# Kernel tuning notes

Hardware: AMD Instinct MI355X
Metric: run time of the kernel (lower is better)

Reference implementation:

```python
import jax
import jax.numpy as jnp
from jax import lax
import numpy as np

D_MODEL = 2048
BATCH = 4
SEQ = 8192
DEPTH = 2

GRID_W = 64
CTX_LEN = 256
HEAD_DIM = 128
MIX_WIDTH = D_MODEL
NA_WIDTH = MIX_WIDTH // 4
POOL_WIDTH = MIX_WIDTH // 4
WA_WIDTH = MIX_WIDTH - NA_WIDTH - POOL_WIDTH
NA_HEADS = NA_WIDTH // HEAD_DIM
NA_WIN_H = 8
NA_WIN_W = 16
POOL_WINDOWS = (2, 4, 8, 16)
POOL_GROUPS = len(POOL_WINDOWS)
POOL_GROUP_DIM = POOL_WIDTH // POOL_GROUPS
WA_Q_HEADS = WA_WIDTH // HEAD_DIM
WA_KV_HEADS = WA_Q_HEADS // 4
WA_KV_WIDTH = WA_KV_HEADS * HEAD_DIM
WA_WINDOW = 128
WA_BLOCK = 128
IN_WIDTH = 3 * NA_WIDTH + POOL_WIDTH + WA_WIDTH + 2 * WA_KV_WIDTH
D_FF = 256 * ((8 * D_MODEL // 3 + 255) // 256)
N_MOD = 9
MACARON_WEIGHT = 0.5
ROPE_BASE = 10000.0
ROPE_AXIS_DIM = HEAD_DIM // 2
RMS_EPS = 1e-6
NEG_INF = -1e30


def rms_norm(x, g):
    xf = x.astype(jnp.float32)
    y = xf * lax.rsqrt(jnp.mean(jnp.square(xf), axis=-1, keepdims=True) + RMS_EPS)
    return (y * g.astype(jnp.float32)).astype(x.dtype)


def heads(t, n):
    return t.reshape(t.shape[0], t.shape[1], n, HEAD_DIM)


def half_ffn(x, shift, scale, gate, norm_g, wi, wo):
    h = rms_norm(x, norm_g) * (1 + scale) + shift
    a, b = jnp.split(h @ wi, 2, axis=-1)
    return x + MACARON_WEIGHT * gate * ((jax.nn.silu(a) * b) @ wo)


def split_projection(p):
    sizes = [NA_WIDTH, NA_WIDTH, NA_WIDTH, POOL_WIDTH, WA_WIDTH, WA_KV_WIDTH, WA_KV_WIDTH]
    offsets = [int(o) for o in np.cumsum(sizes)[:-1]]
    return jnp.split(p, offsets, axis=-1)


def axial_rope_tables(n):
    t = jnp.arange(n, dtype=jnp.int32)
    row = (t // GRID_W).astype(jnp.float32)
    col = (t % GRID_W).astype(jnp.float32)
    inv_freq = ROPE_BASE ** (-jnp.arange(0, ROPE_AXIS_DIM, 2, dtype=jnp.float32) / ROPE_AXIS_DIM)
    ang_r = row[:, None] * inv_freq[None, :]
    ang_c = col[:, None] * inv_freq[None, :]
    return (jnp.cos(ang_r), jnp.sin(ang_r), jnp.cos(ang_c), jnp.sin(ang_c))


def rotate(x, cos, sin):
    x1, x2 = jnp.split(x, 2, axis=-1)
    cos = cos[None, :, None, :]
    sin = sin[None, :, None, :]
    return jnp.concatenate([x1 * cos - x2 * sin, x2 * cos + x1 * sin], axis=-1)


def apply_axial_rope(x, tables):
    cos_r, sin_r, cos_c, sin_c = tables
    xr, xc = jnp.split(x.astype(jnp.float32), 2, axis=-1)
    return jnp.concatenate([rotate(xr, cos_r, sin_r), rotate(xc, cos_c, sin_c)], axis=-1).astype(x.dtype)


def context_attention(q, k, v, sink):
    B, C, Hq, d = q.shape
    Hk = k.shape[2]
    G = Hq // Hk
    qg = q.reshape(B, C, Hk, G, d)
    s = jnp.einsum('bqkgd,bckd->bkgqc', qg, k, preferred_element_type=jnp.float32) * (HEAD_DIM ** -0.5)
    if sink is not None:
        s_sink = jnp.broadcast_to(sink.astype(jnp.float32).reshape(1, Hk, G, 1, 1), s.shape[:-1] + (1,))
        s = jnp.concatenate([s, s_sink], axis=-1)
    p = jax.nn.softmax(s, axis=-1)[..., :C].astype(v.dtype)
    return jnp.einsum('bkgqc,bckd->bqkgd', p, v).reshape(B, C, Hq * d)


def neighbourhood_attention(q, k, v, kc, vc, rpb):
    B, S, H, d = q.shape
    rows = S // GRID_W
    kh = min(NA_WIN_H, rows)
    kw = NA_WIN_W
    qg = q.reshape(B, rows, GRID_W, H, d)
    kg = k.reshape(B, rows, GRID_W, H, d)
    vg = v.reshape(B, rows, GRID_W, H, d)
    col = jnp.arange(GRID_W)
    c0 = jnp.clip(col - kw // 2, 0, GRID_W - kw)
    col_idx = c0[:, None] + jnp.arange(kw)[None, :]
    col_off = col_idx - col[:, None] + (NA_WIN_W - 1)
    rpb_f = rpb.astype(jnp.float32)
    scale = HEAD_DIM ** -0.5
    n_nb = kh * kw

    def one_row(r):
        r0 = jnp.clip(r - kh // 2, 0, rows - kh)
        q_r = lax.dynamic_index_in_dim(qg, r, axis=1, keepdims=False)
        k_rows = lax.dynamic_slice_in_dim(kg, r0, kh, axis=1)
        v_rows = lax.dynamic_slice_in_dim(vg, r0, kh, axis=1)
        k_nb = k_rows[:, :, col_idx]
        v_nb = v_rows[:, :, col_idx]
        row_off = r0 + jnp.arange(kh) - r + (NA_WIN_H - 1)
        bias = jnp.take(rpb_f, row_off, axis=1)[:, :, col_off]
        bias = jnp.transpose(bias, (0, 2, 1, 3))
        s_nb = jnp.einsum('bqhd,biqjhd->bhqij', q_r, k_nb, preferred_element_type=jnp.float32) * scale + bias[None]
        s_ctx = jnp.einsum('bqhd,bchd->bhqc', q_r, kc, preferred_element_type=jnp.float32) * scale
        s = jnp.concatenate([s_nb.reshape(B, H, GRID_W, n_nb), s_ctx], axis=-1)
        p = jax.nn.softmax(s, axis=-1).astype(v.dtype)
        p_nb = p[..., :n_nb].reshape(B, H, GRID_W, kh, kw)
        p_ctx = p[..., n_nb:]
        return jnp.einsum('bhqij,biqjhd->bqhd', p_nb, v_nb) + jnp.einsum('bhqc,bchd->bqhd', p_ctx, vc)

    out = lax.map(one_row, jnp.arange(rows))
    return jnp.moveaxis(out, 0, 1).reshape(B, S, H * d)


def window_attention(q, k, v, kc, vc, sink):
    B, S, Hq, d = q.shape
    Hk = k.shape[2]
    G = Hq // Hk
    C = kc.shape[1]
    nblk = S // WA_BLOCK
    nloc = 3 * WA_BLOCK
    qb = q.reshape(B, nblk, WA_BLOCK, Hk, G, d)

    def band(t):
        tp = jnp.pad(t, ((0, 0), (WA_BLOCK, WA_BLOCK), (0, 0), (0, 0))).reshape(B, nblk + 2, WA_BLOCK, Hk, d)
        return jnp.concatenate([tp[:, :-2], tp[:, 1:-1], tp[:, 2:]], axis=2)

    kb = band(k)
    vb = band(v)
    j = jnp.arange(nloc)
    p_idx = jnp.arange(WA_BLOCK)
    n_idx = jnp.arange(nblk)
    in_window = jnp.abs(j[None, :] - WA_BLOCK - p_idx[:, None]) <= WA_WINDOW
    key_pos = n_idx[:, None] * WA_BLOCK + j[None, :] - WA_BLOCK
    in_seq = (key_pos >= 0) & (key_pos < S)
    mask = in_window[None, :, :] & in_seq[:, None, :]
    scale = HEAD_DIM ** -0.5
    s_loc = jnp.einsum('bnqkgd,bnskd->bkgnqs', qb, kb, preferred_element_type=jnp.float32) * scale
    s_loc = jnp.where(mask, s_loc, NEG_INF)
    s_ctx = jnp.einsum('bnqkgd,bckd->bkgnqc', qb, kc, preferred_element_type=jnp.float32) * scale
    s_sink = jnp.broadcast_to(sink.astype(jnp.float32).reshape(1, Hk, G, 1, 1, 1), s_loc.shape[:-1] + (1,))
    prob = jax.nn.softmax(jnp.concatenate([s_loc, s_ctx, s_sink], axis=-1), axis=-1).astype(v.dtype)
    out = (jnp.einsum('bkgnqs,bnskd->bnqkgd', prob[..., :nloc], vb)
           + jnp.einsum('bkgnqc,bckd->bnqkgd', prob[..., nloc:nloc + C], vc))
    return out.reshape(B, S, Hq * d)


def multiscale_pool(u, w, scale):
    B, L, C = u.shape
    uf = u.astype(jnp.float32)
    csum = jnp.concatenate([jnp.zeros((B, 1, C), jnp.float32), jnp.cumsum(uf, axis=1)], axis=1)
    t = jnp.arange(L)
    parts = []
    for g, win in enumerate(POOL_WINDOWS):
        lo = jnp.maximum(t - win // 2, 0)
        hi = jnp.minimum(t + win - win // 2 - 1, L - 1)
        sl = slice(g * POOL_GROUP_DIM, (g + 1) * POOL_GROUP_DIM)
        cg = csum[:, :, sl]
        mean = (cg[:, hi + 1] - cg[:, lo]) / (hi - lo + 1).astype(jnp.float32)[None, :, None]
        parts.append(mean - uf[:, :, sl])
    dlt = jnp.stack(parts, axis=2).astype(u.dtype)
    y = jnp.einsum('blgc,gce->blge', dlt, w) * scale.reshape(POOL_GROUPS, POOL_GROUP_DIM)
    return y.reshape(B, L, C)


def setup_inputs(seed: int = 0) -> dict:
    key = jax.random.key(seed)
    ks = jax.random.split(key, 19)
    nrm = jax.random.normal
    L, D, F = DEPTH, D_MODEL, D_FF
    return {
        'x': nrm(ks[0], (BATCH, SEQ, D), jnp.float32),
        'c': nrm(ks[1], (BATCH, D), jnp.float32),
        'ctx': nrm(ks[2], (BATCH, CTX_LEN, D), jnp.float32),
        'c_ctx': nrm(ks[3], (D,), jnp.float32),
        'w_mod': nrm(ks[4], (L, D, N_MOD * D), jnp.float32) * (0.5 * D ** -0.5),
        'b_mod': nrm(ks[5], (L, N_MOD * D), jnp.float32) * 0.01,
        'norm_w': 1.0 + 0.02 * nrm(ks[6], (L, 3, D), jnp.float32),
        'ffn1_wi': nrm(ks[7], (L, D, 2 * F), jnp.float32) * D ** -0.5,
        'ffn1_wo': nrm(ks[8], (L, F, D), jnp.float32) * F ** -0.5,
        'ffn2_wi': nrm(ks[9], (L, D, 2 * F), jnp.float32) * D ** -0.5,
        'ffn2_wo': nrm(ks[10], (L, F, D), jnp.float32) * F ** -0.5,
        'w_in': nrm(ks[11], (L, D, IN_WIDTH), jnp.float32) * D ** -0.5,
        'w_out': nrm(ks[12], (L, MIX_WIDTH, D), jnp.float32) * MIX_WIDTH ** -0.5,
        'na_qk_gain': 1.0 + 0.02 * nrm(ks[13], (L, 2, HEAD_DIM), jnp.float32),
        'na_rpb': 0.02 * nrm(ks[14], (L, NA_HEADS, 2 * NA_WIN_H - 1, 2 * NA_WIN_W - 1), jnp.float32),
        'pool_w': nrm(ks[15], (L, POOL_GROUPS, POOL_GROUP_DIM, POOL_GROUP_DIM), jnp.float32) * POOL_GROUP_DIM ** -0.5,
        'pool_scale': 1.0 + 0.02 * nrm(ks[16], (L, POOL_WIDTH), jnp.float32),
        'wa_qk_gain': 1.0 + 0.02 * nrm(ks[17], (L, 2, HEAD_DIM), jnp.float32),
        'wa_sink': 0.5 * nrm(ks[18], (L, WA_Q_HEADS), jnp.float32),
    }


def reference(x, c, ctx, c_ctx, w_mod, b_mod, norm_w, ffn1_wi, ffn1_wo, ffn2_wi, ffn2_wo,
              w_in, w_out, na_qk_gain, na_rpb, pool_w, pool_scale, wa_qk_gain, wa_sink):
    S = x.shape[1]
    rope = axial_rope_tables(S)
    for l in range(DEPTH):
        last = l == DEPTH - 1
        mx = jnp.split((jax.nn.silu(c) @ w_mod[l] + b_mod[l])[:, None, :], N_MOD, axis=-1)
        mc = jnp.split((jax.nn.silu(c_ctx) @ w_mod[l] + b_mod[l])[None, None, :], N_MOD, axis=-1)

        x = half_ffn(x, mx[0], mx[1], mx[2], norm_w[l, 0], ffn1_wi[l], ffn1_wo[l])
        ctx = half_ffn(ctx, mc[0], mc[1], mc[2], norm_w[l, 0], ffn1_wi[l], ffn1_wo[l])

        hx = rms_norm(x, norm_w[l, 1]) * (1 + mx[4]) + mx[3]
        hc = rms_norm(ctx, norm_w[l, 1]) * (1 + mc[4]) + mc[3]
        nq, nk, nv, u, wq, wk, wv = split_projection(hx @ w_in[l])
        cnq, cnk, cnv, cu, cwq, cwk, cwv = split_projection(hc @ w_in[l])

        na_kc = rms_norm(heads(cnk, NA_HEADS), na_qk_gain[l, 1])
        na_vc = heads(cnv, NA_HEADS)
        wa_kc = rms_norm(heads(cwk, WA_KV_HEADS), wa_qk_gain[l, 1])
        wa_vc = heads(cwv, WA_KV_HEADS)

        a_out = neighbourhood_attention(rms_norm(heads(nq, NA_HEADS), na_qk_gain[l, 0]),
                                        rms_norm(heads(nk, NA_HEADS), na_qk_gain[l, 1]),
                                        heads(nv, NA_HEADS), na_kc, na_vc, na_rpb[l])
        b_out = multiscale_pool(u, pool_w[l], pool_scale[l])
        q_wa = apply_axial_rope(rms_norm(heads(wq, WA_Q_HEADS), wa_qk_gain[l, 0]), rope)
        k_wa = apply_axial_rope(rms_norm(heads(wk, WA_KV_HEADS), wa_qk_gain[l, 1]), rope)
        c_out = window_attention(q_wa, k_wa, heads(wv, WA_KV_HEADS), wa_kc, wa_vc, wa_sink[l])
        x = x + mx[5] * (jnp.concatenate([a_out, b_out, c_out], axis=-1) @ w_out[l])

        if not last:
# ... rest of the reference not shown
```

## Files before the change

kernel.hip:

```cpp
#include <hip/hip_runtime.h>
#include <cstdio>
#include <cstdint>

#ifndef DBG_MASK
#define DBG_MASK 0xFFF
#endif
#ifndef DUPMASK
#define DUPMASK 0
#endif
#ifndef ATT_PIPE2
#define ATT_PIPE2 1
#endif
#ifndef LAYER_UNROLL
#define LAYER_UNROLL 2
#endif
#ifndef MK_SINGLE
#define MK_SINGLE 1
#endif

#define GAS __attribute__((address_space(1)))
#define LAS __attribute__((address_space(3)))
typedef unsigned short bf16_t;
typedef short bf16x8 __attribute__((ext_vector_type(8)));
typedef short s16x4 __attribute__((ext_vector_type(4)));
typedef float f32x4 __attribute__((ext_vector_type(4)));
typedef float f32x16 __attribute__((ext_vector_type(16)));
typedef unsigned u32x4 __attribute__((ext_vector_type(4)));
typedef unsigned u32x2 __attribute__((ext_vector_type(2)));

constexpr int DM = 2048, NBATCH = 4, SEQ = 8192, NCTX = 256, DFF = 5632, INW = 3584, DEPTH = 2, MODW = 9 * DM;
constexpr int ML = NBATCH * SEQ, MC = NBATCH * NCTX, MT = ML + MC;
constexpr float LOG2E = 1.4426950408889634f;
constexpr float QSCALE = 0.088388347648318440f * LOG2E;
constexpr int PC_NQ = 0, PC_NK = 512, PC_NV = 1024, PC_U = 1536, PC_WQ = 2048, PC_WK = 3072, PC_WV = 3328;

constexpr size_t MiB = 1u << 20;
constexpr size_t WS_CTL = 0, CTL_ZERO_BYTES = 1 * MiB;
constexpr size_t WS_MOD = 256 * 1024;
constexpr size_t WS_ROPE = 1 * MiB;
constexpr size_t WS_W = 2 * MiB;
constexpr size_t W_WI1 = 0, W_WO1 = 44 * MiB, W_WIN = 66 * MiB, W_WOUT = 80 * MiB, W_WI2 = 88 * MiB, W_WO2 = 132 * MiB, W_LAYER = 154 * MiB;
constexpr size_t WS_XC = WS_W + 2 * W_LAYER;
constexpr size_t WS_H = WS_XC + 8 * MiB;
constexpr size_t WS_HID = WS_H + 132 * MiB;
constexpr size_t WS_P = WS_HID;
constexpr size_t WS_MIX = WS_HID + 231 * MiB;
constexpr size_t WS_END = WS_HID + 363 * MiB;
static_assert((size_t)MT * DFF * 2 == 363 * MiB && (size_t)MT * INW * 2 == 231 * MiB && (size_t)MT * DM * 2 == 132 * MiB, "ws map");
static_assert(WS_MOD + (size_t)DEPTH * 5 * MODW * 4 <= CTL_ZERO_BYTES, "MOD inside the zeroed region");
constexpr int CW_BAR = 4096;

constexpr int LDS_BYTES = 147456;
constexpr int LDSCTL_OFF = LDS_BYTES - 512;

__device__ __forceinline__ unsigned f2bf(float f) { unsigned u = __builtin_bit_cast(unsigned, f); return (u + 0x7fffu + ((u >> 16) & 1u)) >> 16; }
__device__ __forceinline__ unsigned cvt_pk_bf16(float lo, float hi) { unsigned r; asm volatile("v_cvt_pk_bf16_f32 %0, %1, %2" : "=v"(r) : "v"(lo), "v"(hi)); return r; }
__device__ __forceinline__ float bf2f(unsigned short b) { return __builtin_bit_cast(float, (unsigned)b << 16); }
__device__ __forceinline__ float wave_sum(float v) {
#pragma unroll
    for (int o = 1; o < 64; o <<= 1) v += __shfl_xor(v, o);
    return v;
}
#define LDS_WAIT() asm volatile("s_waitcnt lgkmcnt(0)" ::: "memory")
#define VM_WAIT() asm volatile("s_waitcnt vmcnt(0)" ::: "memory")

namespace pg8 {
constexpr int BM = 256, BK = 64, HALF = 128, HTB = HALF * BK * 2, STAGE_BYTES = 8 * HTB, NXCD = 8, WGM = 8;
__host__ __device__ __forceinline__ int lds_byte(int r, int c) { const int st = (r >> 4) * 2 + (c >> 5), rr = r & 15, cc = c & 31, ob = rr * 64 + cc * 2; return st * 1024 + (ob ^ (((ob >> 9) & 1) << 5)); }
__host__ __device__ __forceinline__ void stage_rc(int b, int& R, int& C) { const int st = b / 1024, sb = b % 1024, swz = sb ^ (((sb >> 9) & 1) << 5); R = (st >> 1) * 16 + swz / 64; C = (st & 1) * 32 + (swz % 64) / 2; }
__host__ __device__ __forceinline__ int perm32(int rho) { const int n = rho >> 4, i = rho & 15; return 8 * (i >> 2) + 4 * n + (i & 3); }
struct Unit { int pm, pn; };
struct Gemm { const bf16_t* A; const bf16_t* Bt; int M, N, K; };
struct StaticOrder {
    int nM, nN, nwg, G, c;
    __host__ __device__ void init(int M, int N, int G_, int c_) { nM = M / BM; nN = N / BM; nwg = nM * nN; G = G_; c = c_; }
    __host__ __device__ bool next(int i, Unit& u) const {
        const long L = (long)i * G + c; if (L >= nwg) return false;
        int wgid = (int)L; { const int q = nwg / NXCD, r = nwg % NXCD, xcd = wgid % NXCD, off = wgid / NXCD; wgid = (xcd < r ? xcd * (q + 1) : r * (q + 1) + (xcd - r) * q) + off; }
        const int nig = WGM * nN, gid = wgid / nig, fm = gid * WGM, gsz = (nM - fm) < WGM ? (nM - fm) : WGM;
        u.pm = fm + ((wgid % nig) % gsz); u.pn = (wgid % nig) / gsz; return true;
    }
    __device__ __forceinline__ void a_ready(const Unit&) const {}
    __device__ __forceinline__ void done(const Unit&) const {}
};

struct EpiBf16 {
    static constexpr bool PERM = true, AFTER_DRAIN = false;
    bf16_t* O; int ldc;
    __device__ __forceinline__ void operator()(const f32x4 (&acc)[2][2][4][2], const Unit& u, int wr, int wc, int fr, int fq) const {
        const int row0 = u.pm * BM + wr * 64 + fr, col0 = u.pn * BM + wc * 32 + 8 * fq;
#pragma unroll
        for (int ai = 0; ai < 2; ++ai)
#pragma unroll
            for (int m = 0; m < 4; ++m) { bf16_t* rowp = O + (size_t)(row0 + ai * HALF + m * 16) * ldc + col0;
#pragma unroll
                for (int bj = 0; bj < 2; ++bj) { const f32x4 v0 = acc[ai][bj][m][0], v1 = acc[ai][bj][m][1];
                    u32x4 w; w.x = cvt_pk_bf16(v0[0], v0[1]); w.y = cvt_pk_bf16(v0[2], v0[3]); w.z = cvt_pk_bf16(v1[0], v1[1]); w.w = cvt_pk_bf16(v1[2], v1[3]);
                    *(u32x4*)(rowp + bj * HALF) = w; } }
    }
};
__device__ __forceinline__ float silu_mul(float a, float b) { return a * b * __builtin_amdgcn_rcpf(1.0f + __builtin_amdgcn_exp2f(-a * LOG2E)); }
struct EpiSwiglu {
    static constexpr bool PERM = true, AFTER_DRAIN = false;
    bf16_t* O;
    __device__ __forceinline__ void operator()(const f32x4 (&acc)[2][2][4][2], const Unit& u, int wr, int wc, int fr, int fq) const {
        const int row0 = u.pm * BM + wr * 64 + fr, col0 = u.pn * HALF + wc * 32 + 8 * fq;
#pragma unroll
        for (int ai = 0; ai < 2; ++ai)
#pragma unroll
            for (int m = 0; m < 4; ++m) { bf16_t* rowp = O + (size_t)(row0 + ai * HALF + m * 16) * DFF + col0;
                const f32x4 a0 = acc[ai][0][m][0], a1 = acc[ai][0][m][1], b0 = acc[ai][1][m][0], b1 = acc[ai][1][m][1];
                u32x4 w; w.x = cvt_pk_bf16(silu_mul(a0[0], b0[0]), silu_mul(a0[1], b0[1])); w.y = cvt_pk_bf16(silu_mul(a0[2], b0[2]), silu_mul(a0[3], b0[3]));
                w.z = cvt_pk_bf16(silu_mul(a1[0], b1[0]), silu_mul(a1[1], b1[1])); w.w = cvt_pk_bf16(silu_mul(a1[2], b1[2]), silu_mul(a1[3], b1[3]));
                *(u32x4*)rowp = w; }
    }
};
struct EpiResid {
    static constexpr bool PERM = false, AFTER_DRAIN = false;
    const float* xin_l; const float* xin_c; float* xout_l; float* xout_c; const float* gate; float gs;
    __device__ __forceinline__ void operator()(const f32x4 (&acc)[2][2][4][2], const Unit& u, int wr, int wc, int fr, int fq) const {
        const bool lat = u.pm < (ML / BM); const int s = lat ? (u.pm >> 5) : 4;
        const float* xi = lat ? xin_l + (size_t)u.pm * BM * DM : xin_c + (size_t)(u.pm - ML / BM) * BM * DM;
        float* xo = lat ? xout_l + (size_t)u.pm * BM * DM : xout_c + (size_t)(u.pm - ML / BM) * BM * DM;
        const int r0 = wr * 64 + fr, col0 = u.pn * BM + wc * 32 + 4 * fq;
        const float* gp = gate + (size_t)s * MODW + col0;
#pragma unroll
        for (int bj = 0; bj < 2; ++bj)
#pragma unroll
            for (int n = 0; n < 2; ++n) { const f32x4 gv = *(const f32x4*)(gp + bj * HALF + n * 16) * gs;
#pragma unroll
                for (int ai = 0; ai < 2; ++ai)
#pragma unroll
                    for (int m = 0; m < 4; ++m) { const size_t off = (size_t)(r0 + ai * HALF + m * 16) * DM + col0 + bj * HALF + n * 16;
                        const f32x4 xv = *(const f32x4*)(xi + off); *(f32x4*)(xo + off) = xv + gv * acc[ai][bj][m][n]; } }
    }
};

template <class Epi, class Sched, bool ALIGN_EPI = false, bool SP2 = false>
__device__ __forceinline__ void gemm_phase(LAS unsigned char* lds, const Gemm g, const Sched& S, const Epi& E) {
    int tid = threadIdx.x; asm volatile("" : "+v"(tid));
    const int wid = __builtin_amdgcn_readfirstlane(tid >> 6), lane = tid & 63, wr = wid >> 2, wc = wid & 3, fr = lane & 15, fq = lane >> 4;
    const int K = g.K, nt = K / BK;
    unsigned voffA[2], voffB[2];
#pragma unroll
    for (int i = 0; i < 2; ++i) { int R, C; stage_rc(tid * 16 + i * 8192, R, C); const int Rb = Epi::PERM ? ((R & ~31) + perm32(R & 31)) : R;
        voffA[i] = (unsigned)(R * K + C) * 2u; voffB[i] = (unsigned)(Rb * K + C) * 2u; }
    const size_t kstep = (size_t)(BK * 2);
    const size_t hstep = (size_t)HALF * K * 2;
    const size_t tstep = 2 * hstep;
    const unsigned ldsw = (unsigned)wid * 1024u;
    const int aoff = lds_byte(wr * 64 + fr, fq * 8), boff = lds_byte(wc * 32 + fr, fq * 8);
#define PG8_SA(b, h) (((b) * 2 + (h)) * HTB)
#define PG8_SB(b, h) ((4 + (b) * 2 + (h)) * HTB)
#define PG8_STAGE(bufoff, gbase, voff) do { _Pragma("unroll") for (int _i = 0; _i < 2; ++_i) \
        __builtin_amdgcn_global_load_lds((const unsigned*)((const char*)(gbase) + (voff)[_i]), (LAS unsigned*)(lds + (bufoff) + ldsw + _i * 8192), 16, 0, 0); } while (0)
#define PG8_LDA(dst, b, h) do { _Pragma("unroll") for (int m = 0; m < 4; ++m) _Pragma("unroll") for (int k = 0; k < 2; ++k) dst[m][k] = *(const LAS bf16x8*)(lds + PG8_SA(b, h) + aoff + m * 2048 + k * 1024); } while (0)
#define PG8_LDB(dst, b, h) do { _Pragma("unroll") for (int n = 0; n < 2; ++n) _Pragma("unroll") for (int k = 0; k < 2; ++k) dst[n][k] = *(const LAS bf16x8*)(lds + PG8_SB(b, h) + boff + n * 2048 + k * 1024); } while (0)
#define PG8_MMA(ai, bj, At, Bt) do { __builtin_amdgcn_s_setprio(1); _Pragma("unroll") for (int m = 0; m < 4; ++m) _Pragma("unroll") for (int n = 0; n < 2; ++n) _Pragma("unroll") for (int k = 0; k < 2; ++k) \
        acc[ai][bj][m][n] = __builtin_amdgcn_mfma_f32_16x16x32_bf16(Bt[n][k], At[m][k], acc[ai][bj][m][n], 0, 0, 0); __builtin_amdgcn_s_setprio(0); } while (0)
#define PG8_WAIT_V(n) asm volatile("s_waitcnt vmcnt(" #n ")" ::: "memory")
#define PG8_WAIT_L(n) asm volatile("s_waitcnt lgkmcnt(" #n ")" ::: "memory")
#define PG8_BAR __builtin_amdgcn_s_barrier()
#define PG8_SCHED __builtin_amdgcn_sched_barrier(0)
    Unit cur, nxt; int ui = 0;
    if (!S.next(0, cur)) return;
    f32x4 acc[2][2][4][2];
#pragma unroll
    for (int a = 0; a < 2; ++a)
#pragma unroll
        for (int b = 0; b < 2; ++b)
#pragma unroll
            for (int m = 0; m < 4; ++m)
#pragma unroll
                for (int n = 0; n < 2; ++n) acc[a][b][m][n] = (f32x4){0.f, 0.f, 0.f, 0.f};
    bf16x8 At[4][2], B0[2][2], B1[2][2];
    const char* cA = (const char*)g.A + (size_t)cur.pm * tstep; const char* cB = (const char*)g.Bt + (size_t)cur.pn * tstep;
    S.a_ready(cur);
    if constexpr (SP2) {
        PG8_STAGE(PG8_SB(0, 0), cB, voffB); PG8_STAGE(PG8_SB(0, 1), cB + hstep, voffB); PG8_STAGE(PG8_SA(0, 0), cA, voffA); PG8_STAGE(PG8_SA(0, 1), cA + hstep, voffA);
        if (wr == 1) PG8_BAR;
        PG8_WAIT_V(2); PG8_BAR;
        PG8_STAGE(PG8_SB(1, 0), cB + kstep, voffB); PG8_STAGE(PG8_SA(1, 0), cA + kstep, voffA); PG8_STAGE(PG8_SB(1, 1), cB + hstep + kstep, voffB);
        PG8_WAIT_V(6); PG8_BAR;
    } else {
        PG8_STAGE(PG8_SB(0, 0), cB, voffB); PG8_STAGE(PG8_SA(0, 0), cA, voffA); PG8_STAGE(PG8_SB(0, 1), cB + hstep, voffB); PG8_STAGE(PG8_SA(0, 1), cA + hstep, voffA);
        if (wr == 1) PG8_BAR;
        PG8_WAIT_V(4); PG8_BAR;
        PG8_STAGE(PG8_SB(1, 0), cB + kstep, voffB); PG8_STAGE(PG8_SA(1, 0), cA + kstep, voffA); PG8_STAGE(PG8_SB(1, 1), cB + hstep + kstep, voffB);
        PG8_WAIT_V(6); PG8_BAR;
    }
    for (;;) {
        const bool has_next = S.next(ui + 1, nxt);
        const char* nA = has_next ? (const char*)g.A + (size_t)nxt.pm * tstep : cA; const char* nB = has_next ? (const char*)g.Bt + (size_t)nxt.pn * tstep : cB;
        for (int t = 0; t < nt; t += 2) {
            const bool last = (t == nt - 2);
            const char* a1 = cA + (size_t)(t + 1) * kstep;
            const char* a2 = last ? nA : cA + (size_t)(t + 2) * kstep; const char* b2 = last ? nB : cB + (size_t)(t + 2) * kstep;
            const char* a3 = a2 + kstep; const char* b3 = b2 + kstep;
            if (last && has_next) S.a_ready(nxt);
            if constexpr (SP2) {
            PG8_LDB(B0, 0, 0); PG8_LDB(B1, 0, 1); PG8_SCHED; PG8_LDA(At, 0, 0); PG8_STAGE(PG8_SA(1, 1), a1 + hstep, voffA);
            PG8_WAIT_V(8); PG8_WAIT_L(0); PG8_BAR; PG8_MMA(0, 0, At, B0); PG8_MMA(0, 1, At, B1); PG8_BAR; PG8_SCHED;
            PG8_LDA(At, 0, 1); PG8_STAGE(PG8_SB(0, 0), b2, voffB); PG8_STAGE(PG8_SB(0, 1), b2 + hstep, voffB); PG8_STAGE(PG8_SA(0, 0), a2, voffA);
            PG8_WAIT_V(8); PG8_WAIT_L(0); PG8_BAR; PG8_MMA(1, 0, At, B0); PG8_MMA(1, 1, At, B1); PG8_BAR; PG8_SCHED;
            PG8_LDB(B0, 1, 0); PG8_LDB(B1, 1, 1); PG8_SCHED; PG8_LDA(At, 1, 0); PG8_STAGE(PG8_SA(0, 1), a2 + hstep, voffA);
            PG8_WAIT_V(8); PG8_WAIT_L(0); PG8_BAR; PG8_MMA(0, 0, At, B0); PG8_MMA(0, 1, At, B1); PG8_BAR; PG8_SCHED;
            PG8_LDA(At, 1, 1); PG8_STAGE(PG8_SB(1, 0), b3, voffB); PG8_STAGE(PG8_SB(1, 1), b3 + hstep, voffB); PG8_STAGE(PG8_SA(1, 0), a3, voffA);
            PG8_WAIT_V(8); PG8_WAIT_L(0); PG8_BAR; PG8_MMA(1, 0, At, B0); PG8_MMA(1, 1, At, B1); PG8_BAR; PG8_SCHED;
            } else {
            PG8_LDB(B0, 0, 0); PG8_SCHED; PG8_LDA(At, 0, 0); PG8_STAGE(PG8_SA(1, 1), a1 + hstep, voffA);
            PG8_WAIT_L(8); PG8_BAR; PG8_WAIT_L(0); PG8_MMA(0, 0, At, B0); PG8_BAR; PG8_SCHED;
            PG8_LDB(B1, 0, 1); PG8_STAGE(PG8_SB(0, 0), b2, voffB);
            PG8_BAR; PG8_WAIT_L(0); PG8_MMA(0, 1, At, B1); PG8_BAR;
            PG8_LDA(At, 0, 1); PG8_STAGE(PG8_SA(0, 0), a2, voffA);
            PG8_BAR; PG8_WAIT_L(0); PG8_MMA(1, 0, At, B0); PG8_BAR; PG8_SCHED;
            PG8_STAGE(PG8_SB(0, 1), b2 + hstep, voffB);
            PG8_WAIT_V(6); PG8_BAR; PG8_MMA(1, 1, At, B1); PG8_BAR;
            PG8_LDB(B0, 1, 0); PG8_SCHED; PG8_LDA(At, 1, 0); PG8_STAGE(PG8_SA(0, 1), a2 + hstep, voffA);
            PG8_WAIT_L(8); PG8_BAR; PG8_WAIT_L(0); PG8_MMA(0, 0, At, B0); PG8_BAR; PG8_SCHED;
            PG8_LDB(B1, 1, 1); PG8_STAGE(PG8_SB(1, 0), b3, voffB);
            PG8_BAR; PG8_WAIT_L(0); PG8_MMA(0, 1, At, B1); PG8_BAR;
            PG8_LDA(At, 1, 1); PG8_STAGE(PG8_SA(1, 0), a3, voffA);
            PG8_BAR; PG8_WAIT_L(0); PG8_MMA(1, 0, At, B0); PG8_BAR; PG8_SCHED;
            PG8_STAGE(PG8_SB(1, 1), b3 + hstep, voffB);
            PG8_WAIT_V(6); PG8_BAR; PG8_MMA(1, 1, At, B1); PG8_BAR;
            }
        }
        if constexpr (ALIGN_EPI) { if (wr == 0) PG8_BAR; }
        if constexpr (!Epi::AFTER_DRAIN) { E(acc, cur, wr, wc, fr, fq); S.done(cur); }
        if (!has_next) break;
#pragma unroll
        for (int a = 0; a < 2; ++a)
#pragma unroll
            for (int b = 0; b < 2; ++b)
#pragma unroll
                for (int m = 0; m < 4; ++m)
#pragma unroll
                    for (int n = 0; n < 2; ++n) acc[a][b][m][n] = (f32x4){0.f, 0.f, 0.f, 0.f};
        cur = nxt; cA = nA; cB = nB; ++ui;
        if constexpr (ALIGN_EPI) { if (wr == 1) PG8_BAR; }
    }
    PG8_WAIT_V(0);
    if constexpr (!ALIGN_EPI) { if (wr == 0) PG8_BAR; }
    PG8_BAR;
#undef PG8_SA
#undef PG8_SB
#undef PG8_STAGE
#undef PG8_LDA
#undef PG8_LDB
#undef PG8_MMA
#undef PG8_WAIT_V
#undef PG8_WAIT_L
#undef PG8_BAR
#undef PG8_SCHED
}
}

namespace att {
constexpr int SHM_V = 64 * 128 * 2, SHM_K = SHM_V;
constexpr int OFF_V = 0, OFF_K = 2 * SHM_V, OFF_WS = 4 * SHM_V, OFF_OST = OFF_WS + 2048, OST_WAVE = 32 * 272, OFF_RPB = OFF_OST + 8 * OST_WAVE, ATT_LDS_END = OFF_RPB + 2048;
static_assert(ATT_LDS_END <= LDSCTL_OFF, "attention LDS map");
constexpr float THR = 11.5f;
#define KSWZ(row, colB) ((row) * 256 + ((colB) ^ (((row) & 7) << 4)))
#define SBAR() __builtin_amdgcn_sched_barrier(0)
__device__ __forceinline__ int crow(int r, int hi) { return (r & 3) + 8 * (r >> 2) + 4 * hi; }
__device__ __forceinline__ void partialSM(f32x16& p0, f32x16& p1, float& m_reg, float& mn, float& alpha) {
    float pmax = p0[0];
#pragma unroll
    for (int r = 1; r < 16; ++r) pmax = fmaxf(pmax, p0[r]);
#pragma unroll
    for (int r = 0; r < 16; ++r) pmax = fmaxf(pmax, p1[r]);
    { auto rr = __builtin_amdgcn_permlane32_swap(__float_as_uint(pmax), __float_as_uint(pmax), false, false);
      pmax = fmaxf(__uint_as_float(rr[0]), __uint_as_float(rr[1])); }
    if (__builtin_expect(__all(pmax - m_reg <= THR), 1)) { mn = m_reg; alpha = 1.f; }
    else { mn = fmaxf(m_reg, pmax); alpha = __builtin_amdgcn_exp2f(m_reg - mn); m_reg = mn; }
#pragma unroll
// ... 384 lines not shown
    __syncthreads();
    f32x16 acc[4] = {};
#pragma unroll
    for (int ks = 0; ks < 8; ++ks) { const bf16x8 a = *(const LAS bf16x8*)(lds + POOL_A_OFF + (32 * wid + r32) * POOL_AS + (16 * ks + 8 * hi) * 2);
#pragma unroll
        for (int nbk = 0; nbk < 4; ++nbk) { const bf16x8 bb = *(const LAS bf16x8*)(lds + POOL_B_OFF + (32 * nbk + r32) * POOL_AS + (16 * ks + 8 * hi) * 2);
            acc[nbk] = __builtin_amdgcn_mfma_f32_32x32x16_bf16(a, bb, acc[nbk], 0, 0, 0); } }
#pragma unroll
    for (int nbk = 0; nbk < 4; ++nbk) { const int e = 32 * nbk + r32; const float sc = pscale[g * 128 + e];
#pragma unroll
        for (int r = 0; r < 16; ++r) { const int row = rowbase + 32 * wid + att::crow(r, hi);
            MIX[(size_t)row * DM + 512 + g * 128 + e] = (bf16_t)f2bf(acc[nbk][r] * sc); } }
}

constexpr int NPH = 1 + 11 * DEPTH;
struct Args { const float* in[19]; float* out; unsigned char* ws; int ph_lo, ph_hi; };

template <int PHMASK> __global__ void __launch_bounds__(512, 2) fwd_kernel(Args args) {
    extern __shared__ __attribute__((aligned(16))) unsigned char lds_raw[];
    LAS unsigned char* lds = (LAS unsigned char*)lds_raw;
    const int G = gridDim.x, ngw = G * 8;
#define PHASE_IDS() int tid = threadIdx.x; asm volatile("" : "+v"(tid)); const int lane = tid & 63, wave = __builtin_amdgcn_readfirstlane(tid >> 6); \
    int bx = blockIdx.x; asm volatile("" : "+s"(bx)); const int vcu = (G % 8 == 0) ? (bx % 8) * (G / 8) + bx / 8 : bx; const int gw = vcu * 8 + wave; (void)lane; (void)gw; (void)vcu
    unsigned char* ws = args.ws;
    unsigned* ctl = (unsigned*)(ws + WS_CTL);
    float* MOD = (float*)(ws + WS_MOD);
    float* ROPE = (float*)(ws + WS_ROPE);
    float* XC = (float*)(ws + WS_XC);
    float* DUML = (float*)(ws + WS_END); float* DUMC = (float*)(ws + WS_END + 256 * MiB);
    bf16_t* H = (bf16_t*)(ws + WS_H); bf16_t* HID = (bf16_t*)(ws + WS_HID); bf16_t* P = (bf16_t*)(ws + WS_P); bf16_t* MIX = (bf16_t*)(ws + WS_MIX);
    const float* x_in = args.in[0]; const float* c_in = args.in[1]; const float* ctx_in = args.in[2]; const float* cctx_in = args.in[3];
    const float* w_mod = args.in[4]; const float* b_mod = args.in[5]; const float* norm_w = args.in[6];
    const float* na_gain = args.in[13]; const float* na_rpb = args.in[14]; const float* pool_w = args.in[15]; const float* pool_scale = args.in[16];
    const float* wa_gain = args.in[17]; const float* wa_sink = args.in[18];
    float* xout = args.out;

    { const int t0 = threadIdx.x; if (t0 < 128) ((LAS unsigned*)(lds + LDSCTL_OFF))[t0] = 0u; }
    __syncthreads();
    const int lo = args.ph_lo, hi = args.ph_hi;
#if MK_SINGLE
    XcdBarrier bar = xcd_barrier_post(ctl + CW_BAR, (volatile LAS unsigned*)(lds + LDSCTL_OFF + 32));
#define GRID_BAR() xcd_barrier(bar)
#else
#define GRID_BAR() do { } while (0)
#endif
#define IN(k) (lo <= (k) && (k) < hi)
#define PHON(k) ((PHMASK >> (k)) & 1)
#define DUPREP(k) _Pragma("unroll") for (int rep = 0; rep <= ((DUPMASK >> (k)) & 1); ++rep)
#define ISDUMMY(k) (rep < ((DUPMASK >> (k)) & 1))
#define SEAM(k) do { if (IN((k) + 1)) GRID_BAR(); } while (0)

    if (PHON(0) && IN(0)) {
        PHASE_IDS();
        LAS float* scr = (LAS float*)(lds + wave * 16384);
        constexpr int I_WI = (DM / 64) * (2 * DFF / 64), I_WO = (DFF / 64) * (DM / 64), I_IN = (DM / 64) * (INW / 64), I_OUT = (DM / 64) * (DM / 64);
        constexpr int I_LAYER = 2 * I_WI + 2 * I_WO + I_IN + I_OUT;
        DUPREP(0)
        for (int it = gw; it < DEPTH * I_LAYER; it += ngw) {
            const int l = it / I_LAYER; int r = it - l * I_LAYER;
            unsigned char* wl = ws + WS_W + (size_t)l * W_LAYER;
            if (r < I_WI) { transpose_item(args.in[7] + (size_t)l * DM * 2 * DFF, DM, 2 * DFF, (bf16_t*)(wl + W_WI1), true, r, lane); continue; } r -= I_WI;
            if (r < I_WI) { transpose_item(args.in[9] + (size_t)l * DM * 2 * DFF, DM, 2 * DFF, (bf16_t*)(wl + W_WI2), true, r, lane); continue; } r -= I_WI;
            if (r < I_WO) { transpose_item(args.in[8] + (size_t)l * DFF * DM, DFF, DM, (bf16_t*)(wl + W_WO1), false, r, lane); continue; } r -= I_WO;
            if (r < I_WO) { transpose_item(args.in[10] + (size_t)l * DFF * DM, DFF, DM, (bf16_t*)(wl + W_WO2), false, r, lane); continue; } r -= I_WO;
            if (r < I_IN) { transpose_item(args.in[11] + (size_t)l * DM * INW, DM, INW, (bf16_t*)(wl + W_WIN), false, r, lane); continue; } r -= I_IN;
            transpose_item(args.in[12] + (size_t)l * DM * DM, DM, DM, (bf16_t*)(wl + W_WOUT), false, r, lane);
        }
        for (int it = gw; it < DEPTH * 72 * 16; it += ngw) {
            const int l = it / (72 * 16), r = it - l * (72 * 16), cc = r >> 4, ks = r & 15;
            LAS float* sv = scr;
            for (int i = lane; i < 5 * 128; i += 64) { const int s = i >> 7, k = ks * 128 + (i & 127); sv[i] = silu_f(s < 4 ? c_in[s * DM + k] : cctx_in[k]); }
            LDS_WAIT(); asm volatile("" ::: "memory");
            const float* wp = w_mod + ((size_t)l * DM + ks * 128) * MODW + cc * 256 + 4 * lane;
            f32x4 a0 = {0, 0, 0, 0}, a1 = a0, a2 = a0, a3 = a0, a4 = a0;
#pragma unroll 8
            for (int k = 0; k < 128; ++k) { const f32x4 w = *(const f32x4*)(wp + (size_t)k * MODW);
                a0 += w * sv[k]; a1 += w * sv[128 + k]; a2 += w * sv[256 + k]; a3 += w * sv[384 + k]; a4 += w * sv[512 + k]; }
            if (ks == 0) { const f32x4 bb = *(const f32x4*)(b_mod + (size_t)l * MODW + cc * 256 + 4 * lane); a0 += bb; a1 += bb; a2 += bb; a3 += bb; a4 += bb; }
            float* mo = MOD + (size_t)l * 5 * MODW + cc * 256 + 4 * lane;
#pragma unroll
            for (int j = 0; j < 4; ++j) { unsafeAtomicAdd(mo + j, a0[j]); unsafeAtomicAdd(mo + MODW + j, a1[j]); unsafeAtomicAdd(mo + 2 * MODW + j, a2[j]); unsafeAtomicAdd(mo + 3 * MODW + j, a3[j]); unsafeAtomicAdd(mo + 4 * MODW + j, a4[j]); }
            LDS_WAIT(); asm volatile("" ::: "memory");
        }
        { const int gt = gw * 64 + lane; if (gt < 128 * 32) { const int pos = gt >> 5, i = gt & 31; const float f = exp2f(-(float)i * 0.4152410118609203f); float c, s; sincos_small((float)pos * f, c, s); ROPE[2 * gt] = c; ROPE[2 * gt + 1] = s; } }
        SEAM(0);
    }

#pragma unroll LAYER_UNROLL
    for (int l = 0; l < DEPTH; ++l) {
        const int pb = 1 + 11 * l;
        unsigned char* wl = ws + WS_W + (size_t)l * W_LAYER;
        const float* modl = MOD + (size_t)l * 5 * MODW;
        const float* nw = norm_w + (size_t)l * 3 * DM;
        const float* xl_cur = (l == 0) ? x_in : xout;
        const float* xc_cur = (l == 0) ? ctx_in : XC;
        const bool lastl = (l == DEPTH - 1); const int MPOST = lastl ? ML : MT;

        if (PHON(1) && IN(pb + 0)) { DUPREP(1) { PHASE_IDS(); norm_phase(xl_cur, xc_cur, nw, modl, 0, 1, H, MT, gw, ngw, lane); } SEAM(pb + 0); }
        if (PHON(2) && IN(pb + 1)) {
            DUPREP(2) {
            PHASE_IDS();
            pg8::Gemm g{H, (const bf16_t*)(wl + W_WI1), MT, 2 * DFF, DM}; pg8::StaticOrder S; S.init(MT, 2 * DFF, G, bx);
            pg8::EpiSwiglu E{HID};
            pg8::gemm_phase<pg8::EpiSwiglu, pg8::StaticOrder, true, true>(lds, g, S, E);
            }
            SEAM(pb + 1);
        }
        if (PHON(3) && IN(pb + 2)) {
            DUPREP(3) {
            PHASE_IDS();
            pg8::Gemm g{HID, (const bf16_t*)(wl + W_WO1), MT, DM, DFF}; pg8::StaticOrder S; S.init(MT, DM, G, bx);
            pg8::EpiResid E{xl_cur, xc_cur, ISDUMMY(3) ? DUML : xout, ISDUMMY(3) ? DUMC : XC, modl + 2 * DM, 0.5f};
            pg8::gemm_phase<pg8::EpiResid, pg8::StaticOrder, true, true>(lds, g, S, E);
            }
            SEAM(pb + 2);
        }
        if (PHON(4) && IN(pb + 3)) { DUPREP(4) { PHASE_IDS(); norm_phase(xout, XC, nw + DM, modl, 3, 4, H, MT, gw, ngw, lane); } SEAM(pb + 3); }
        if (PHON(5) && IN(pb + 4)) {
            DUPREP(5) {
            PHASE_IDS();
            pg8::Gemm g{H, (const bf16_t*)(wl + W_WIN), MT, INW, DM}; pg8::StaticOrder S; S.init(MT, INW, G, bx);
            pg8::EpiBf16 E{P, INW};
            pg8::gemm_phase<pg8::EpiBf16, pg8::StaticOrder, true, true>(lds, g, S, E);
            }
            SEAM(pb + 4);
        }
        if (PHON(6) && IN(pb + 5)) { PHASE_IDS(); prep_phase(P, na_gain + (size_t)l * 256, wa_gain + (size_t)l * 256, ROPE, gw * 64 + lane, ngw * 64); SEAM(pb + 5); }
        if (PHON(7) && IN(pb + 6)) {
            DUPREP(7) {
            PHASE_IDS();
            const float* sinkp = wa_sink + l * 8; const float* rpbp = na_rpb + (size_t)l * 4 * 15 * 31;
            constexpr int U_WA = 1024, U_NA = 512;
            const int U_CN = lastl ? 0 : 16, U_CW = lastl ? 0 : 32, U_ATT = U_WA + U_NA + U_CN + U_CW, U_POOL = (MPOST / 256) * 4;
            for (int idx = vcu; idx < U_ATT + U_POOL; idx += G) {
                if (idx < U_WA) { att::attn_unit(P, MIX, sinkp, rpbp, 0, idx >> 8, (idx >> 2) & 63, idx & 3, (LAS char*)lds); }
                else if (idx < U_WA + U_NA) { const int r = idx - U_WA; att::attn_unit(P, MIX, sinkp, rpbp, 1, r >> 7, (r >> 2) & 31, r & 3, (LAS char*)lds); }
                else if (idx < U_WA + U_NA + U_CN) { const int r = idx - U_WA - U_NA; att::attn_unit(P, MIX, sinkp, rpbp, 2, r >> 2, r & 3, 0, (LAS char*)lds); }
                else if (idx < U_ATT) { const int r = idx - U_WA - U_NA - U_CN; att::attn_unit(P, MIX, sinkp, rpbp, 3, r >> 3, r & 7, 0, (LAS char*)lds); }
                else { const int r = idx - U_ATT; __syncthreads(); pool_unit(P, MIX, pool_w + (size_t)l * 4 * 16384, pool_scale + (size_t)l * 512, r >> 2, r & 3, (LAS char*)lds); }
            }
            }
            SEAM(pb + 6);
        }
        if (PHON(8) && IN(pb + 7)) {
            DUPREP(8) {
            PHASE_IDS();
            pg8::Gemm g{MIX, (const bf16_t*)(wl + W_WOUT), MPOST, DM, DM}; pg8::StaticOrder S; S.init(MPOST, DM, G, bx);
            pg8::EpiResid E{xout, XC, ISDUMMY(8) ? DUML : xout, ISDUMMY(8) ? DUMC : XC, modl + 5 * DM, 1.0f};
            pg8::gemm_phase<pg8::EpiResid, pg8::StaticOrder, true, true>(lds, g, S, E);
            }
            SEAM(pb + 7);
        }
        if (PHON(9) && IN(pb + 8)) { DUPREP(9) { PHASE_IDS(); norm_phase(xout, XC, nw + 2 * DM, modl, 6, 7, H, MPOST, gw, ngw, lane); } SEAM(pb + 8); }
        if (PHON(10) && IN(pb + 9)) {
            DUPREP(10) {
            PHASE_IDS();
            pg8::Gemm g{H, (const bf16_t*)(wl + W_WI2), MPOST, 2 * DFF, DM}; pg8::StaticOrder S; S.init(MPOST, 2 * DFF, G, bx);
            pg8::EpiSwiglu E{HID};
            pg8::gemm_phase<pg8::EpiSwiglu, pg8::StaticOrder, true, true>(lds, g, S, E);
            }
            SEAM(pb + 9);
        }
        if (PHON(11) && IN(pb + 10)) {
            DUPREP(11) {
            PHASE_IDS();
            pg8::Gemm g{HID, (const bf16_t*)(wl + W_WO2), MPOST, DM, DFF}; pg8::StaticOrder S; S.init(MPOST, DM, G, bx);
            pg8::EpiResid E{xout, XC, ISDUMMY(11) ? DUML : xout, ISDUMMY(11) ? DUMC : XC, modl + 8 * DM, 0.5f};
            pg8::gemm_phase<pg8::EpiResid, pg8::StaticOrder, true, true>(lds, g, S, E);
            }
            if (l + 1 < DEPTH) SEAM(pb + 10);
        }
    }
#undef IN
#undef SEAM
#undef GRID_BAR
}

template <int PHMASK> static bool prep_kernel(int& per_cu) {
    if (hipFuncSetAttribute((const void*)fwd_kernel<PHMASK>, hipFuncAttributeMaxDynamicSharedMemorySize, LDS_BYTES) != hipSuccess) { fprintf(stderr, "kernel_launch: hipFuncSetAttribute failed (mask %x)\n", PHMASK); return false; }
    if (hipOccupancyMaxActiveBlocksPerMultiprocessor(&per_cu, (const void*)fwd_kernel<PHMASK>, 512, LDS_BYTES) != hipSuccess || per_cu < 1) fprintf(stderr, "kernel_launch: occupancy query reports %d (mask %x)\n", per_cu, PHMASK);
    (void)hipGetLastError();
    return true;
}
template <int PHMASK> static void launch_k(int grid, const Args& a, hipStream_t stream) { hipLaunchKernelGGL(fwd_kernel<PHMASK>, dim3(grid), dim3(512), LDS_BYTES, stream, a); }
extern "C" void kernel_launch(void* const* d_in, const int* in_sizes, int n_in, void* d_out, int out_size, void* d_ws, size_t ws_size, hipStream_t stream) {
    static int grid = 0;
    if (grid == 0) {
        if (n_in != 19 || in_sizes[0] != ML * DM || out_size != ML * DM || ws_size < WS_END + (DUPMASK ? 264 * MiB : 0)) {
            fprintf(stderr, "kernel_launch: shape mismatch: n_in %d in0 %d out %d ws %zu (need %zu)\n", n_in, n_in > 0 ? in_sizes[0] : -1, out_size, ws_size, (size_t)WS_END); grid = -1; return; }
        int dev = 0, cus = 0, per_cu = 0; bool ok = true;
        if (hipGetDevice(&dev) != hipSuccess || hipDeviceGetAttribute(&cus, hipDeviceAttributeMultiprocessorCount, dev) != hipSuccess) { grid = -1; return; }
#if MK_SINGLE
        ok = prep_kernel<0xFFF>(per_cu);
#else
        ok = prep_kernel<1>(per_cu) && prep_kernel<2>(per_cu) && prep_kernel<4>(per_cu) && prep_kernel<8>(per_cu) && prep_kernel<16>(per_cu) && prep_kernel<32>(per_cu) && prep_kernel<64>(per_cu)
          && prep_kernel<128>(per_cu) && prep_kernel<256>(per_cu) && prep_kernel<512>(per_cu) && prep_kernel<1024>(per_cu) && prep_kernel<2048>(per_cu);
#endif
        if (!ok) { grid = -1; return; }
        grid = cus;
    }
    if (grid < 0) return;
    if (hipMemsetAsync((char*)d_ws + WS_CTL, 0, CTL_ZERO_BYTES, stream) != hipSuccess) { fprintf(stderr, "kernel_launch: memset failed\n"); return; }
    Args a{};
    for (int i = 0; i < 19; ++i) a.in[i] = (const float*)d_in[i];
    a.out = (float*)d_out; a.ws = (unsigned char*)d_ws;
#if MK_SINGLE
    a.ph_lo = 0; a.ph_hi = NPH;
    launch_k<0xFFF>(grid, a, stream);
#else
    for (int ph = 0; ph < NPH; ++ph) { a.ph_lo = ph; a.ph_hi = ph + 1;
        const int bit = (ph == 0) ? 0 : 1 + (ph - 1) % 11;
        switch (bit) { case 0: launch_k<1>(grid, a, stream); break; case 1: launch_k<2>(grid, a, stream); break; case 2: launch_k<4>(grid, a, stream); break; case 3: launch_k<8>(grid, a, stream); break;
            case 4: launch_k<16>(grid, a, stream); break; case 5: launch_k<32>(grid, a, stream); break; case 6: launch_k<64>(grid, a, stream); break; case 7: launch_k<128>(grid, a, stream); break;
            case 8: launch_k<256>(grid, a, stream); break; case 9: launch_k<512>(grid, a, stream); break; case 10: launch_k<1024>(grid, a, stream); break; default: launch_k<2048>(grid, a, stream); break; } }
#endif
    const hipError_t le = hipPeekAtLastError();
    if (le != hipSuccess) fprintf(stderr, "kernel_launch: launch failed: %s\n", hipGetErrorName(le));
}
```

Measured before the change: 11.16 ms.

## Split-K context rows of residual GEMMs with atomic accumulation into context buffer

The context rows (MC=1024) are taken out of the three residual down-projection GEMMs (FFN1 out, mixer out, FFN2 out), leaving only latent rows in the main tile schedule. The context part runs as a separate 4-way split-K GEMM spread over 128 workgroups, whose epilogue atomically adds gated partial sums into XC, which is now copied from ctx_in in the prologue. The aim is to shorten the tail of the last scheduling wave, where a few context tiles would otherwise run the full K loop on few CUs. The cost is float atomics, nondeterministic summation order, and an extra GEMM pass per phase.

```diff
diff --git a/kernel.hip b/kernel.hip
--- a/kernel.hip
+++ b/kernel.hip
@@ -69,8 +69,8 @@
 __host__ __device__ __forceinline__ int lds_byte(int r, int c) { const int st = (r >> 4) * 2 + (c >> 5), rr = r & 15, cc = c & 31, ob = rr * 64 + cc * 2; return st * 1024 + (ob ^ (((ob >> 9) & 1) << 5)); }
 __host__ __device__ __forceinline__ void stage_rc(int b, int& R, int& C) { const int st = b / 1024, sb = b % 1024, swz = sb ^ (((sb >> 9) & 1) << 5); R = (st >> 1) * 16 + swz / 64; C = (st & 1) * 32 + (swz % 64) / 2; }
 __host__ __device__ __forceinline__ int perm32(int rho) { const int n = rho >> 4, i = rho & 15; return 8 * (i >> 2) + 4 * n + (i & 3); }
-struct Unit { int pm, pn; };
-struct Gemm { const bf16_t* A; const bf16_t* Bt; int M, N, K; };
+struct Unit { int pm, pn; unsigned koff; };
+struct Gemm { const bf16_t* A; const bf16_t* Bt; int M, N, K, ld; };
 struct StaticOrder {
     int nM, nN, nwg, G, c;
     __host__ __device__ void init(int M, int N, int G_, int c_) { nM = M / BM; nN = N / BM; nwg = nM * nN; G = G_; c = c_; }
@@ -78,7 +78,7 @@
         const long L = (long)i * G + c; if (L >= nwg) return false;
         int wgid = (int)L; { const int q = nwg / NXCD, r = nwg % NXCD, xcd = wgid % NXCD, off = wgid / NXCD; wgid = (xcd < r ? xcd * (q + 1) : r * (q + 1) + (xcd - r) * q) + off; }
         const int nig = WGM * nN, gid = wgid / nig, fm = gid * WGM, gsz = (nM - fm) < WGM ? (nM - fm) : WGM;
-        u.pm = fm + ((wgid % nig) % gsz); u.pn = (wgid % nig) / gsz; return true;
+        u.pm = fm + ((wgid % nig) % gsz); u.pn = (wgid % nig) / gsz; u.koff = 0u; return true;
     }
     __device__ __forceinline__ void a_ready(const Unit&) const {}
     __device__ __forceinline__ void done(const Unit&) const {}
@@ -136,11 +136,36 @@
     }
 };
 
+struct CtxSplitOrder {
+    int c; unsigned kq_bytes;
+    __device__ bool next(int i, Unit& u) const { if (i != 0 || c >= 128) return false; const int t = c >> 2; u.pm = t & 3; u.pn = t >> 2; u.koff = (unsigned)(c & 3) * kq_bytes; return true; }
+    __device__ __forceinline__ void a_ready(const Unit&) const {}
+    __device__ __forceinline__ void done(const Unit&) const {}
+};
+struct EpiResidAtomic {
+    static constexpr bool PERM = false, AFTER_DRAIN = false;
+    float* xc; const float* gate; float gs;
+    __device__ __forceinline__ void operator()(const f32x4 (&acc)[2][2][4][2], const Unit& u, int wr, int wc, int fr, int fq) const {
+        float* xo = xc + (size_t)u.pm * BM * DM;
+        const int r0 = wr * 64 + fr, col0 = u.pn * BM + wc * 32 + 4 * fq;
+        const float* gp = gate + col0;
+#pragma unroll
+        for (int bj = 0; bj < 2; ++bj)
+#pragma unroll
+            for (int n = 0; n < 2; ++n) { const f32x4 gv = *(const f32x4*)(gp + bj * HALF + n * 16) * gs;
+#pragma unroll
+                for (int ai = 0; ai < 2; ++ai)
+#pragma unroll
+                    for (int m = 0; m < 4; ++m) { float* p = xo + (size_t)(r0 + ai * HALF + m * 16) * DM + col0 + bj * HALF + n * 16; const f32x4 v = gv * acc[ai][bj][m][n];
+                        unsafeAtomicAdd(p, v[0]); unsafeAtomicAdd(p + 1, v[1]); unsafeAtomicAdd(p + 2, v[2]); unsafeAtomicAdd(p + 3, v[3]); } }
+    }
+};
+
 template <class Epi, class Sched, bool ALIGN_EPI = false, bool SP2 = false>
 __device__ __forceinline__ void gemm_phase(LAS unsigned char* lds, const Gemm g, const Sched& S, const Epi& E) {
     int tid = threadIdx.x; asm volatile("" : "+v"(tid));
     const int wid = __builtin_amdgcn_readfirstlane(tid >> 6), lane = tid & 63, wr = wid >> 2, wc = wid & 3, fr = lane & 15, fq = lane >> 4;
-    const int K = g.K, nt = K / BK;
+    const int K = g.ld, nt = g.K / BK;
     unsigned voffA[2], voffB[2];
 #pragma unroll
     for (int i = 0; i < 2; ++i) { int R, C; stage_rc(tid * 16 + i * 8192, R, C); const int Rb = Epi::PERM ? ((R & ~31) + perm32(R & 31)) : R;
@@ -174,7 +199,7 @@
 #pragma unroll
                 for (int n = 0; n < 2; ++n) acc[a][b][m][n] = (f32x4){0.f, 0.f, 0.f, 0.f};
     bf16x8 At[4][2], B0[2][2], B1[2][2];
-    const char* cA = (const char*)g.A + (size_t)cur.pm * tstep; const char* cB = (const char*)g.Bt + (size_t)cur.pn * tstep;
+    const char* cA = (const char*)g.A + (size_t)cur.pm * tstep + cur.koff; const char* cB = (const char*)g.Bt + (size_t)cur.pn * tstep + cur.koff;
     S.a_ready(cur);
     if constexpr (SP2) {
         PG8_STAGE(PG8_SB(0, 0), cB, voffB); PG8_STAGE(PG8_SB(0, 1), cB + hstep, voffB); PG8_STAGE(PG8_SA(0, 0), cA, voffA); PG8_STAGE(PG8_SA(0, 1), cA + hstep, voffA);
@@ -191,7 +216,7 @@
     }
     for (;;) {
         const bool has_next = S.next(ui + 1, nxt);
-        const char* nA = has_next ? (const char*)g.A + (size_t)nxt.pm * tstep : cA; const char* nB = has_next ? (const char*)g.Bt + (size_t)nxt.pn * tstep : cB;
+        const char* nA = has_next ? (const char*)g.A + (size_t)nxt.pm * tstep + nxt.koff : cA; const char* nB = has_next ? (const char*)g.Bt + (size_t)nxt.pn * tstep + nxt.koff : cB;
         for (int t = 0; t < nt; t += 2) {
             const bool last = (t == nt - 2);
             const char* a1 = cA + (size_t)(t + 1) * kstep;
@@ -742,6 +767,7 @@
             for (int j = 0; j < 4; ++j) { unsafeAtomicAdd(mo + j, a0[j]); unsafeAtomicAdd(mo + MODW + j, a1[j]); unsafeAtomicAdd(mo + 2 * MODW + j, a2[j]); unsafeAtomicAdd(mo + 3 * MODW + j, a3[j]); unsafeAtomicAdd(mo + 4 * MODW + j, a4[j]); }
             LDS_WAIT(); asm volatile("" ::: "memory");
         }
+        for (int i = gw * 64 + lane; i < MC * DM / 4; i += ngw * 64) ((f32x4*)XC)[i] = ((const f32x4*)ctx_in)[i];
         { const int gt = gw * 64 + lane; if (gt < 128 * 32) { const int pos = gt >> 5, i = gt & 31; const float f = exp2f(-(float)i * 0.4152410118609203f); float c, s; sincos_small((float)pos * f, c, s); ROPE[2 * gt] = c; ROPE[2 * gt + 1] = s; } }
         SEAM(0);
     }
@@ -753,14 +779,14 @@
         const float* modl = MOD + (size_t)l * 5 * MODW;
         const float* nw = norm_w + (size_t)l * 3 * DM;
         const float* xl_cur = (l == 0) ? x_in : xout;
-        const float* xc_cur = (l == 0) ? ctx_in : XC;
+        const float* xc_cur = XC;
         const bool lastl = (l == DEPTH - 1); const int MPOST = lastl ? ML : MT;
 
         if (PHON(1) && IN(pb + 0)) { DUPREP(1) { PHASE_IDS(); norm_phase(xl_cur, xc_cur, nw, modl, 0, 1, H, MT, gw, ngw, lane); } SEAM(pb + 0); }
         if (PHON(2) && IN(pb + 1)) {
             DUPREP(2) {
             PHASE_IDS();
-            pg8::Gemm g{H, (const bf16_t*)(wl + W_WI1), MT, 2 * DFF, DM}; pg8::StaticOrder S; S.init(MT, 2 * DFF, G, bx);
+            pg8::Gemm g{H, (const bf16_t*)(wl + W_WI1), MT, 2 * DFF, DM, DM}; pg8::StaticOrder S; S.init(MT, 2 * DFF, G, bx);
             pg8::EpiSwiglu E{HID};
             pg8::gemm_phase<pg8::EpiSwiglu, pg8::StaticOrder, true, true>(lds, g, S, E);
             }
@@ -769,9 +795,14 @@
         if (PHON(3) && IN(pb + 2)) {
             DUPREP(3) {
             PHASE_IDS();
-            pg8::Gemm g{HID, (const bf16_t*)(wl + W_WO1), MT, DM, DFF}; pg8::StaticOrder S; S.init(MT, DM, G, bx);
-            pg8::EpiResid E{xl_cur, xc_cur, ISDUMMY(3) ? DUML : xout, ISDUMMY(3) ? DUMC : XC, modl + 2 * DM, 0.5f};
+            pg8::Gemm g{HID, (const bf16_t*)(wl + W_WO1), ML, DM, DFF, DFF}; pg8::StaticOrder S; S.init(ML, DM, G, bx);
+            pg8::EpiResid E{xl_cur, XC, ISDUMMY(3) ? DUML : xout, XC, modl + 2 * DM, 0.5f};
             pg8::gemm_phase<pg8::EpiResid, pg8::StaticOrder, true, true>(lds, g, S, E);
+            if (!ISDUMMY(3)) {
+                pg8::Gemm gc{HID + (size_t)ML * DFF, (const bf16_t*)(wl + W_WO1), MC, DM, DFF / 4, DFF}; pg8::CtxSplitOrder SC{bx, (unsigned)(DFF / 4) * 2u};
+                pg8::EpiResidAtomic EC{XC, modl + 4 * MODW + 2 * DM, 0.5f};
+                pg8::gemm_phase<pg8::EpiResidAtomic, pg8::CtxSplitOrder, true, true>(lds, gc, SC, EC);
+            }
             }
             SEAM(pb + 2);
         }
@@ -779,7 +810,7 @@
         if (PHON(5) && IN(pb + 4)) {
             DUPREP(5) {
             PHASE_IDS();
-            pg8::Gemm g{H, (const bf16_t*)(wl + W_WIN), MT, INW, DM}; pg8::StaticOrder S; S.init(MT, INW, G, bx);
+            pg8::Gemm g{H, (const bf16_t*)(wl + W_WIN), MT, INW, DM, DM}; pg8::StaticOrder S; S.init(MT, INW, G, bx);
             pg8::EpiBf16 E{P, INW};
             pg8::gemm_phase<pg8::EpiBf16, pg8::StaticOrder, true, true>(lds, g, S, E);
             }
@@ -805,9 +836,14 @@
         if (PHON(8) && IN(pb + 7)) {
             DUPREP(8) {
             PHASE_IDS();
-            pg8::Gemm g{MIX, (const bf16_t*)(wl + W_WOUT), MPOST, DM, DM}; pg8::StaticOrder S; S.init(MPOST, DM, G, bx);
-            pg8::EpiResid E{xout, XC, ISDUMMY(8) ? DUML : xout, ISDUMMY(8) ? DUMC : XC, modl + 5 * DM, 1.0f};
+            pg8::Gemm g{MIX, (const bf16_t*)(wl + W_WOUT), ML, DM, DM, DM}; pg8::StaticOrder S; S.init(ML, DM, G, bx);
+            pg8::EpiResid E{xout, XC, ISDUMMY(8) ? DUML : xout, XC, modl + 5 * DM, 1.0f};
             pg8::gemm_phase<pg8::EpiResid, pg8::StaticOrder, true, true>(lds, g, S, E);
+            if (!lastl && !ISDUMMY(8)) {
+                pg8::Gemm gc{MIX + (size_t)ML * DM, (const bf16_t*)(wl + W_WOUT), MC, DM, DM / 4, DM}; pg8::CtxSplitOrder SC{bx, (unsigned)(DM / 4) * 2u};
+                pg8::EpiResidAtomic EC{XC, modl + 4 * MODW + 5 * DM, 1.0f};
+                pg8::gemm_phase<pg8::EpiResidAtomic, pg8::CtxSplitOrder, true, true>(lds, gc, SC, EC);
+            }
             }
             SEAM(pb + 7);
         }
@@ -815,7 +851,7 @@
         if (PHON(10) && IN(pb + 9)) {
             DUPREP(10) {
             PHASE_IDS();
-            pg8::Gemm g{H, (const bf16_t*)(wl + W_WI2), MPOST, 2 * DFF, DM}; pg8::StaticOrder S; S.init(MPOST, 2 * DFF, G, bx);
+            pg8::Gemm g{H, (const bf16_t*)(wl + W_WI2), MPOST, 2 * DFF, DM, DM}; pg8::StaticOrder S; S.init(MPOST, 2 * DFF, G, bx);
             pg8::EpiSwiglu E{HID};
             pg8::gemm_phase<pg8::EpiSwiglu, pg8::StaticOrder, true, true>(lds, g, S, E);
             }
@@ -824,9 +860,14 @@
         if (PHON(11) && IN(pb + 10)) {
             DUPREP(11) {
             PHASE_IDS();
-            pg8::Gemm g{HID, (const bf16_t*)(wl + W_WO2), MPOST, DM, DFF}; pg8::StaticOrder S; S.init(MPOST, DM, G, bx);
-            pg8::EpiResid E{xout, XC, ISDUMMY(11) ? DUML : xout, ISDUMMY(11) ? DUMC : XC, modl + 8 * DM, 0.5f};
+            pg8::Gemm g{HID, (const bf16_t*)(wl + W_WO2), ML, DM, DFF, DFF}; pg8::StaticOrder S; S.init(ML, DM, G, bx);
+            pg8::EpiResid E{xout, XC, ISDUMMY(11) ? DUML : xout, XC, modl + 8 * DM, 0.5f};
             pg8::gemm_phase<pg8::EpiResid, pg8::StaticOrder, true, true>(lds, g, S, E);
+            if (!lastl && !ISDUMMY(11)) {
+                pg8::Gemm gc{HID + (size_t)ML * DFF, (const bf16_t*)(wl + W_WO2), MC, DM, DFF / 4, DFF}; pg8::CtxSplitOrder SC{bx, (unsigned)(DFF / 4) * 2u};
+                pg8::EpiResidAtomic EC{XC, modl + 4 * MODW + 8 * DM, 0.5f};
+                pg8::gemm_phase<pg8::EpiResidAtomic, pg8::CtxSplitOrder, true, true>(lds, gc, SC, EC);
+            }
             }
             if (l + 1 < DEPTH) SEAM(pb + 10);
         }
```

New measurement: 11.09 ms. About the same (-0.6%).
